# Kernel optimization log

Measured on AMD Instinct MI355X. Metric: run time of the kernel, lower is better.

Reference implementation:

```python
"""Hybrid parallel-branch decoder layer (Griffin-style gated merge of three token mixers).

Inputs:
  x         (BATCH, SEQ, D_MODEL)  residual stream
  mem       (BATCH, MEM_LEN, D_MODEL) fixed memory tokens
  positions (BATCH, SEQ) int32 absolute positions used by rotary embeddings
  per-layer parameters stacked along a leading DEPTH axis
Output:
  (BATCH, SEQ, D_MODEL)

Per layer: h = RMSNorm(x); one combined input projection of h is partitioned into
  branch A: DSA sparse attention (lightweight ReLU indexer -> top-k key gather) + SiLU gate path
  branch B: multi-head latent attention (low-rank q / kv, decoupled rotary key) + SiLU gate path
  branch M: 4-head cross-attention into the memory tokens + SiLU gate path
  three per-channel sigmoid merge gates (one per branch)
Each branch output * silu(gate path) is projected to D_MODEL, the branches are merged by
their sigmoid gates, and one output projection returns to the residual stream.
"""
import jax, jax.numpy as jnp
from jax import lax
import numpy as np

D_MODEL = 1024
BATCH = 8
SEQ = 2048
DEPTH = 1

MEM_LEN = 256
ROPE_THETA = 500000.0
EPS = 1e-6
NEG = -1e30
Q_BLOCK = 128
N_BRANCH = 3
BRANCH_WIDTH = 512
A_HEADS = 8
A_HEAD_DIM = 64
A_ROT = A_HEAD_DIM // 4
IDX_HEADS = 8
IDX_DIM = 64
TOPK_MAX = 256
B_HEADS = 8
B_NOPE = 64
B_ROPE = 32
B_VDIM = 64
B_QK = B_NOPE + B_ROPE
B_Q_RANK = 384
B_KV_RANK = 256
M_HEADS = 4
M_HEAD_DIM = 128

SPLITS = (
    A_HEADS * A_HEAD_DIM,
    A_HEADS * A_HEAD_DIM,
    A_HEADS * A_HEAD_DIM,
    IDX_HEADS * IDX_DIM,
    IDX_DIM,
    IDX_HEADS,
    BRANCH_WIDTH,
    B_Q_RANK,
    B_KV_RANK,
    B_ROPE,
    BRANCH_WIDTH,
    M_HEADS * M_HEAD_DIM,
    BRANCH_WIDTH,
    N_BRANCH * D_MODEL,
)
D_IN = (4 * A_HEADS * A_HEAD_DIM + IDX_DIM + IDX_HEADS + BRANCH_WIDTH
        + B_Q_RANK + B_KV_RANK + B_ROPE + BRANCH_WIDTH
        + M_HEADS * M_HEAD_DIM + BRANCH_WIDTH + N_BRANCH * D_MODEL)


def rms_norm(x, g):
    xf = x.astype(jnp.float32)
    y = xf * lax.rsqrt(jnp.mean(xf * xf, axis=-1, keepdims=True) + EPS)
    return (y * g.astype(jnp.float32)).astype(x.dtype)


def rope_tables(positions, rot_dim):
    inv_freq = ROPE_THETA ** (-(jnp.arange(0, rot_dim, 2, dtype=jnp.float32) / rot_dim))
    ang = positions.astype(jnp.float32)[..., None] * inv_freq
    return jnp.cos(ang), jnp.sin(ang)


def rotate(x, cos, sin):
    half = x.shape[-1] // 2
    x1 = x[..., :half].astype(jnp.float32)
    x2 = x[..., half:].astype(jnp.float32)
    return jnp.concatenate([x1 * cos - x2 * sin, x2 * cos + x1 * sin], axis=-1).astype(x.dtype)


def partial_rope(x, cos, sin):
    rd = 2 * cos.shape[-1]
    return jnp.concatenate([rotate(x[..., :rd], cos, sin), x[..., rd:]], axis=-1)


def to_blocks(t, nb):
    b = t.shape[0]
    return jnp.moveaxis(t.reshape((b, nb, Q_BLOCK) + t.shape[2:]), 1, 0)


def from_blocks(t):
    t = jnp.moveaxis(t, 0, 1)
    return t.reshape((t.shape[0], t.shape[1] * t.shape[2]) + t.shape[3:])


def dsa_attention(q, k, v, qi, ki, wi):
    """q,k,v (B,S,H,D); qi (B,S,HI,DI); ki (B,S,DI); wi (B,S,HI). Causal top-k sparse attention."""
    b, s, h, d = q.shape
    nb = s // Q_BLOCK
    topk = min(TOPK_MAX, s // 4)
    key_pos = jnp.arange(s)
    ki_f = ki.astype(jnp.float32)
    scale = d ** -0.5

    def one_block(args):
        qb, qib, wib, start = args
        q_pos = start + jnp.arange(Q_BLOCK)
        causal = key_pos[None, :] <= q_pos[:, None]
        dots = jnp.einsum('bqhc,bsc->bhqs', qib.astype(jnp.float32), ki_f) * (IDX_DIM ** -0.5)
        index = jnp.einsum('bhqs,bqh->bqs', jax.nn.relu(dots),
                           wib.astype(jnp.float32) * (IDX_HEADS ** -0.5))
        index = jnp.where(causal[None], index, NEG)
        _, idx = lax.top_k(index, topk)
        valid = idx <= q_pos[None, :, None]
        k_sel = jax.vmap(lambda kb, ib: kb[ib])(k, idx)
        v_sel = jax.vmap(lambda vb, ib: vb[ib])(v, idx)
        sc = jnp.einsum('bqhd,bqkhd->bhqk', qb, k_sel).astype(jnp.float32) * scale
        sc = jnp.where(valid[:, None], sc, NEG)
        p = jax.nn.softmax(sc, axis=-1).astype(v.dtype)
        return jnp.einsum('bhqk,bqkhd->bqhd', p, v_sel)

    starts = jnp.arange(nb) * Q_BLOCK
    out = lax.map(one_block, (to_blocks(q, nb), to_blocks(qi, nb), to_blocks(wi, nb), starts))
    return from_blocks(out)


def causal_attention(q, k, v):
    """Dense causal attention swept over 128-query blocks. q,k (B,S,H,Dq); v (B,S,H,Dv)."""
    b, s, h, dq = q.shape
    nb = s // Q_BLOCK
    key_pos = jnp.arange(s)
    scale = dq ** -0.5

    def one_block(args):
        qb, start = args
        q_pos = start + jnp.arange(Q_BLOCK)
        sc = jnp.einsum('bqhd,bkhd->bhqk', qb, k).astype(jnp.float32) * scale
        sc = jnp.where((key_pos[None, :] <= q_pos[:, None])[None, None], sc, NEG)
        p = jax.nn.softmax(sc, axis=-1).astype(v.dtype)
        return jnp.einsum('bhqk,bkhd->bqhd', p, v)

    starts = jnp.arange(nb) * Q_BLOCK
    return from_blocks(lax.map(one_block, (to_blocks(q, nb), starts)))


def setup_inputs(seed: int = 0) -> dict:
    key = jax.random.key(seed)
    ks = jax.random.split(key, 24)
    f32 = jnp.float32

    def w(k, shape, fan_in):
        return jax.random.normal(k, shape, f32) * (fan_in ** -0.5)

    def gain(k, shape):
        return 1.0 + 0.02 * jax.random.normal(k, shape, f32)

    x = jax.random.normal(ks[0], (BATCH, SEQ, D_MODEL), f32)
    mem = jax.random.normal(ks[1], (BATCH, MEM_LEN, D_MODEL), f32)
    offsets = jax.random.randint(ks[2], (BATCH, 1), 0, 4096, dtype=jnp.int32)
    positions = offsets + jnp.arange(SEQ, dtype=jnp.int32)[None, :]
    return {
        "x": x,
        "mem": mem,
        "positions": positions,
        "g_norm": gain(ks[3], (DEPTH, D_MODEL)),
        "w_in": w(ks[4], (DEPTH, D_MODEL, D_IN), D_MODEL),
        "g_qn_a": gain(ks[5], (DEPTH, A_HEAD_DIM)),
        "g_kn_a": gain(ks[6], (DEPTH, A_HEAD_DIM)),
        "g_cq": gain(ks[7], (DEPTH, B_Q_RANK)),
        "g_ckv": gain(ks[8], (DEPTH, B_KV_RANK)),
        "w_uq": w(ks[9], (DEPTH, B_Q_RANK, B_HEADS * B_QK), B_Q_RANK),
        "w_ukv": w(ks[10], (DEPTH, B_KV_RANK, B_HEADS * (B_NOPE + B_VDIM)), B_KV_RANK),
        "g_qn_b": gain(ks[11], (DEPTH, B_QK)),
        "g_kn_b": gain(ks[12], (DEPTH, B_QK)),
        "g_mem": gain(ks[13], (DEPTH, D_MODEL)),
        "w_mem_kv": w(ks[14], (DEPTH, D_MODEL, 2 * M_HEADS * M_HEAD_DIM), D_MODEL),
        "g_qn_m": gain(ks[15], (DEPTH, M_HEAD_DIM)),
        "g_kn_m": gain(ks[16], (DEPTH, M_HEAD_DIM)),
        "w_branch": w(ks[17], (DEPTH, N_BRANCH, BRANCH_WIDTH, D_MODEL), BRANCH_WIDTH),
        "w_out": w(ks[18], (DEPTH, D_MODEL, D_MODEL), D_MODEL),
    }


def reference(x, mem, positions, g_norm, w_in, g_qn_a, g_kn_a, g_cq, g_ckv, w_uq, w_ukv,
              g_qn_b, g_kn_b, g_mem, w_mem_kv, g_qn_m, g_kn_m, w_branch, w_out):
    b, s, _ = x.shape
    m_len = mem.shape[1]
    cos_a, sin_a = rope_tables(positions, A_ROT)
    cos_b, sin_b = rope_tables(positions, B_ROPE)
    split_at = [int(o) for o in np.cumsum(SPLITS)[:-1]]

    for layer in range(DEPTH):
        h = rms_norm(x, g_norm[layer])
        proj = h @ w_in[layer]
        (q_a, k_a, v_a, q_i, k_i, w_i, z_a, c_q, c_kv, k_rope, z_b, q_m, z_m,
         gate_logits) = jnp.split(proj, split_at, axis=-1)

        q_a = partial_rope(rms_norm(q_a.reshape(b, s, A_HEADS, A_HEAD_DIM), g_qn_a[layer]),
                           cos_a[:, :, None], sin_a[:, :, None])
        k_a = partial_rope(rms_norm(k_a.reshape(b, s, A_HEADS, A_HEAD_DIM), g_kn_a[layer]),
                           cos_a[:, :, None], sin_a[:, :, None])
        v_a = v_a.reshape(b, s, A_HEADS, A_HEAD_DIM)
        q_i = partial_rope(q_i.reshape(b, s, IDX_HEADS, IDX_DIM), cos_a[:, :, None], sin_a[:, :, None])
        k_i = partial_rope(k_i, cos_a, sin_a)
        o_a = dsa_attention(q_a, k_a, v_a, q_i, k_i, w_i)

        q_b = (rms_norm(c_q, g_cq[layer]) @ w_uq[layer]).reshape(b, s, B_HEADS, B_QK)
        kv_b = (rms_norm(c_kv, g_ckv[layer]) @ w_ukv[layer]).reshape(b, s, B_HEADS, B_NOPE + B_VDIM)
        k_nope, v_b = kv_b[..., :B_NOPE], kv_b[..., B_NOPE:]
        k_b = jnp.concatenate(
            [k_nope, jnp.broadcast_to(k_rope[:, :, None, :], (b, s, B_HEADS, B_ROPE))], axis=-1)
        q_b = rms_norm(q_b, g_qn_b[layer])
        k_b = rms_norm(k_b, g_kn_b[layer])
        q_b = jnp.concatenate(
            [q_b[..., :B_NOPE], rotate(q_b[..., B_NOPE:], cos_b[:, :, None], sin_b[:, :, None])], axis=-1)
        k_b = jnp.concatenate(
            [k_b[..., :B_NOPE], rotate(k_b[..., B_NOPE:], cos_b[:, :, None], sin_b[:, :, None])], axis=-1)
        o_b = causal_attention(q_b, k_b, v_b)

        kv_m = (rms_norm(mem, g_mem[layer]) @ w_mem_kv[layer]).reshape(b, m_len, 2, M_HEADS, M_HEAD_DIM)
        k_m = rms_norm(kv_m[:, :, 0], g_kn_m[layer])
        v_m = kv_m[:, :, 1]
        q_m = rms_norm(q_m.reshape(b, s, M_HEADS, M_HEAD_DIM), g_qn_m[layer])
        sc_m = jnp.einsum('bqhd,bmhd->bhqm', q_m, k_m).astype(jnp.float32) * (M_HEAD_DIM ** -0.5)
        p_m = jax.nn.softmax(sc_m, axis=-1).astype(v_m.dtype)
        o_m = jnp.einsum('bhqm,bmhd->bqhd', p_m, v_m)

        ys = jnp.stack([
            o_a.reshape(b, s, BRANCH_WIDTH) * jax.nn.silu(z_a),
            o_b.reshape(b, s, BRANCH_WIDTH) * jax.nn.silu(z_b),
            o_m.reshape(b, s, BRANCH_WIDTH) * jax.nn.silu(z_m),
        ], axis=0)
        branch = jnp.einsum('nbsw,nwd->nbsd', ys, w_branch[layer])
        gates = jax.nn.sigmoid(
            gate_logits.reshape(b, s, N_BRANCH, D_MODEL).astype(jnp.float32)).astype(x.dtype)
        merged = jnp.einsum('bsnd,nbsd->bsd', gates, branch)
        x = x + merged @ w_out[layer]
    return x
```

## Files before the change

kernel.hip:

```cpp
#include <hip/hip_runtime.h>
#include <cstdio>
#include <cstdint>
namespace pg8 {
#define PG8_LAS __attribute__((address_space(3)))
typedef unsigned short bf16_t;
typedef short bf16x8 __attribute__((ext_vector_type(8)));
typedef float f32x4 __attribute__((ext_vector_type(4)));
typedef unsigned u32x4 __attribute__((ext_vector_type(4)));
constexpr int BM = 256, BK = 64, HALF = 128, HTB = HALF * BK * 2  , STAGE_BYTES = 8 * HTB, NXCD = 8, WGM = 8;

__host__ __device__ __forceinline__ int lds_byte(int r, int c) { const int st = (r >> 4) * 2 + (c >> 5), rr = r & 15, cc = c & 31, ob = rr * 64 + cc * 2; return st * 1024 + (ob ^ (((ob >> 9) & 1) << 5)); }
__host__ __device__ __forceinline__ void stage_rc(int b, int& R, int& C) { const int st = b / 1024, sb = b % 1024, swz = sb ^ (((sb >> 9) & 1) << 5); R = (st >> 1) * 16 + swz / 64; C = (st & 1) * 32 + (swz % 64) / 2; }
__host__ __device__ __forceinline__ int perm32(int rho) { const int n = rho >> 4, i = rho & 15; return 8 * (i >> 2) + 4 * n + (i & 3); }

struct Unit { int pm, pn; };
struct Gemm { const bf16_t* A; const bf16_t* Bt; int M, N, K, lda; };

struct StaticOrder {
    int nM, nN, nwg, G, c;
    __host__ __device__ void init(int M, int N, int G_, int c_) { nM = M / BM; nN = N / BM; nwg = nM * nN; G = G_; c = c_; }
    __host__ __device__ bool next(int i, Unit& u) const {
        const long L = (long)i * G + c; if (L >= nwg) return false;
        int wgid = (int)L; { const int q = nwg / NXCD, r = nwg % NXCD, xcd = wgid % NXCD, off = wgid / NXCD; wgid = (xcd < r ? xcd * (q + 1) : r * (q + 1) + (xcd - r) * q) + off; }
        const int nig = WGM * nN, gid = wgid / nig, fm = gid * WGM, gsz = (nM - fm) < WGM ? (nM - fm) : WGM;
// ... 164 lines not shown
typedef unsigned short bf16;
typedef unsigned v4u __attribute__((ext_vector_type(4)));
typedef unsigned v2u __attribute__((ext_vector_type(2)));
typedef float f32x4 __attribute__((ext_vector_type(4)));
typedef float f32x16 __attribute__((ext_vector_type(16)));
typedef short bf16x8 __attribute__((ext_vector_type(8)));
typedef short s16x4 __attribute__((ext_vector_type(4)));
typedef float f32x2_t __attribute__((ext_vector_type(2)));
typedef __bf16 bf16x2_t __attribute__((ext_vector_type(2)));

constexpr int NB = 8, SEQ = 2048, DM = 1024, TT = NB * SEQ;
constexpr int DIN = 7912, NP = 7936;
constexpr int PP = 3840, NZG = 4096;
constexpr int MEML = 256;
constexpr float EPS = 1e-6f, NEGF = -1e30f;
constexpr int C_QA = 0, C_KA = 512, C_VA = 1024, C_QI = 1536, C_KI = 2048, C_WI = 2112, C_CQ = 2120, C_CKV = 2504, C_KR = 2760, C_QM = 2792, C_ZM = 3304;
constexpr int C_YA = C_QI, C_YB = C_CQ, C_YM = C_VA;
constexpr float SCALE_A = 0.18033688011112042f;
constexpr float SCALE_B = 0.14724444602590306f;
constexpr float SCALE_M = 0.12751743082459868f;
constexpr float SCALE_I = 0.04419417382415922f;

__constant__ float INVA[8] = {1.0f, 0.1939227432012558f, 0.03760603070259094f, 0.007292664609849453f, 0.0014142135623842478f, 0.00027424818836152554f, 5.3182957344688475e-05f, 1.0313385246263351e-05f};
__constant__ float INVB[16] = {1.0f, 0.44036659598350525f, 0.1939227432012558f, 0.08539710193872452f, 0.03760603070259094f, 0.016560440883040428f, 0.007292664609849453f, 0.0032114461064338684f, 0.0014142135623842478f, 0.0006227724370546639f, 0.00027424818836152554f, 0.00012076973507646471f, 5.3182957344688475e-05f, 2.34199997066753e-05f, 1.0313385246263351e-05f, 4.541670477919979e-06f};

constexpr size_t MiB = 1u << 20;
constexpr size_t WS_CTL = 0;
constexpr size_t WS_WIN = 1 * MiB;
constexpr size_t WS_WUQ = 17 * MiB;
constexpr size_t WS_WUKV = 18 * MiB;
constexpr size_t WS_WMEM = 19 * MiB;
constexpr size_t WS_WBR = 21 * MiB;
constexpr size_t WS_WOUT = 24 * MiB;
constexpr size_t WS_ROPEA = 26 * MiB;
constexpr size_t WS_ROPEB = 27 * MiB;
constexpr size_t WS_MN = 29 * MiB;
constexpr size_t WS_KVM = 33 * MiB;
constexpr size_t WS_VTM = 37 * MiB;
constexpr size_t WS_WI = 39 * MiB;
constexpr size_t WS_MASK = 40 * MiB;
constexpr size_t WS_H = 44 * MiB;
constexpr size_t WS_P = 76 * MiB;
constexpr size_t WS_QB = 196 * MiB;
constexpr size_t WS_KVB = 220 * MiB;
constexpr size_t WS_G1 = 196 * MiB;
constexpr size_t WS_END = 256 * MiB;
constexpr size_t DO_VTA = 0;
constexpr size_t DO_VTB = 16 * MiB;
constexpr size_t DO_KB = 32 * MiB;
constexpr size_t DO_G0 = 0;

constexpr int REP_P0 = 1, REP_PH = 1, REP_G1 = 1, REP_G2 = 1, REP_IDX = 1, REP_ATT = 1, REP_G4 = 1, REP_G5 = 1;
constexpr int REP_IDX1 = 1, REP_SEL = 1;
constexpr int EXTRA_SYNCS = 0, REP_TR = 1, DUMMY_POST1 = 0, DUMMY_POST2 = 0;
constexpr int LDS_BYTES = 147456;
constexpr int LDS_SLOT = LDS_BYTES - 64;

__device__ __forceinline__ unsigned pk2(float lo, float hi) { f32x2_t v = {lo, hi}; bf16x2_t b = __builtin_convertvector(v, bf16x2_t); return __builtin_bit_cast(unsigned, b); }
__device__ __forceinline__ float bflo(unsigned w) { return __uint_as_float(w << 16); }
__device__ __forceinline__ float bfhi(unsigned w) { return __uint_as_float(w & 0xffff0000u); }
__device__ __forceinline__ float bf1(bf16 b) { return __uint_as_float(((unsigned)b) << 16); }
#define UNPACK8(W_, V_) do { V_[0] = bflo((W_)[0]); V_[1] = bfhi((W_)[0]); V_[2] = bflo((W_)[1]); V_[3] = bfhi((W_)[1]); V_[4] = bflo((W_)[2]); V_[5] = bfhi((W_)[2]); V_[6] = bflo((W_)[3]); V_[7] = bfhi((W_)[3]); } while (0)
#define PACK8(V_) (v4u){pk2(V_[0], V_[1]), pk2(V_[2], V_[3]), pk2(V_[4], V_[5]), pk2(V_[6], V_[7])}
__device__ __forceinline__ float wave_sum(float v) {
#pragma unroll
    for (int o = 1; o < 64; o <<= 1) v += __shfl_xor(v, o);
    return v;
}
#define LDS_WAIT() asm volatile("s_waitcnt lgkmcnt(0)" ::: "memory")

__device__ __forceinline__ int win_src(int d) {
    if (d < 2120) return d;
    if (d < 2792) return d + 512;
    if (d < 3816) return d + 1024;
    if (d < 3840) return -1;
    if (d < 4352) return d - 3840 + 2120;
    if (d < 4864) return d - 4352 + 3304;
    return d - 4864 + 4840;
}
template <bool REMAP>
__device__ __forceinline__ void transpose_item(const float* W, int K, int N, int Npad, bf16* WT, LAS float* scr, int item, int lane) {
    const int nblk = Npad / 32, kb = item / nblk, nb = item % nblk, k0 = 64 * kb, n0 = 32 * nb;
    const int nn = REMAP ? win_src(n0 + (lane & 31)) : n0 + (lane & 31); const bool ok = nn >= 0 && nn < N;
#pragma unroll 8
    for (int i = 0; i < 32; ++i) { const int kk = 2 * i + (lane >> 5); scr[kk * 33 + (lane & 31)] = ok ? W[(size_t)(k0 + kk) * N + nn] : 0.f; }
    LDS_WAIT(); asm volatile("" ::: "memory");
    const int c = lane & 7;
#pragma unroll
    for (int j = 0; j < 4; ++j) { const int n = (lane >> 3) + 8 * j; const LAS float* s = scr + (8 * c) * 33 + n;
        v4u o; o.x = pk2(s[0 * 33], s[1 * 33]); o.y = pk2(s[2 * 33], s[3 * 33]); o.z = pk2(s[4 * 33], s[5 * 33]); o.w = pk2(s[6 * 33], s[7 * 33]);
        *(v4u*)(WT + (size_t)(n0 + n) * K + k0 + 8 * c) = o; }
    LDS_WAIT(); asm volatile("" ::: "memory");
}
__device__ __forceinline__ void rms_row_1024(const float* xrow, const float* g, bf16* orow, int lane) {
    const f32x4* xr = (const f32x4*)xrow + lane; const f32x4* gr = (const f32x4*)g + lane;
    f32x4 v[4]; float s = 0.f;
#pragma unroll
    for (int j = 0; j < 4; ++j) { v[j] = xr[64 * j]; s += (v[j].x * v[j].x + v[j].y * v[j].y) + (v[j].z * v[j].z + v[j].w * v[j].w); }
    const float rstd = 1.0f / sqrtf(wave_sum(s) * (1.f / 1024.f) + EPS);
    v2u* o8 = (v2u*)orow + lane;
#pragma unroll
    for (int j = 0; j < 4; ++j) { const f32x4 gg = gr[64 * j]; v2u w; w.x = pk2(v[j].x * rstd * gg.x, v[j].y * rstd * gg.y); w.y = pk2(v[j].z * rstd * gg.z, v[j].w * rstd * gg.w); o8[64 * j] = w; }
}

#define ROPE8(v, sub, c8, s8) do { _Pragma("unroll") for (int j_ = 0; j_ < 8; ++j_) { const float pv_ = __shfl_xor(v[j_], 1); \
        const float r0_ = v[j_] * c8[j_] - pv_ * s8[j_], r1_ = v[j_] * c8[j_] + pv_ * s8[j_]; v[j_] = (sub) == 0 ? r0_ : ((sub) == 1 ? r1_ : v[j_]); } } while (0)
// ... 174 lines not shown
                _Pragma("unroll") for (int i_ = 0; i_ < 4; ++i_) idx_[i_] = __builtin_fmaf(wq[h_], __builtin_fmaxf(a_[i_], 0.f), idx_[i_]); } \
            { const int k0_ = 16 * tile_ + 4 * g; LAS float* d_ = sc + n * SCP + k0_ + (k0_ >> 5); d_[0] = idx_[0]; d_[1] = idx_[1]; d_[2] = idx_[2]; d_[3] = idx_[3]; } } } } while (0)
        if (ngrp > 0) IDX_LOAD(0, 0);
        for (int gp = 0; gp < ngrp; gp += 2) {
            if (gp + 1 < ngrp) IDX_LOAD(1, gp + 1);
            IDX_COMP(0, gp);
            if (gp + 1 < ngrp) { if (gp + 2 < ngrp) IDX_LOAD(0, gp + 2); IDX_COMP(1, gp + 1); }
        }
#undef IDX_LOAD
#undef IDX_COMP
    }
    __syncthreads();
#pragma unroll 1
    for (int qq2 = 0; qq2 < 2 * REP_SEL; ++qq2) { const int qq = qq2 & 1;
        const int q = 2 * w + qq, t = t0 + q;
        unsigned* mrow = MASK + (size_t)(rowbase + t) * 64;
        const int nv = t - 32 * lane + 1;
        const unsigned valid = nv >= 32 ? 0xffffffffu : (nv <= 0 ? 0u : ((1u << nv) - 1u));
        if (t < 256) { mrow[lane] = valid; continue; }
        unsigned u[32];
        const LAS float* srow = sc + q * SCP + 33 * lane;
#pragma unroll
        for (int r = 0; r < 32; ++r) { const float v = srow[r]; u[r] = ((valid >> r) & 1u) ? ord_key(v) : 0u; }
#pragma unroll
        for (int si = 0; si < 5; ++si) { const int sft = 16 >> si;
            const unsigned msk = si == 0 ? 0x0000ffffu : (si == 1 ? 0x00ff00ffu : (si == 2 ? 0x0f0f0f0fu : (si == 3 ? 0x33333333u : 0x55555555u)));
#pragma unroll
            for (int k = 0; k < 32; ++k) if (!(k & sft)) { const unsigned tt = ((u[k] >> sft) ^ u[k + sft]) & msk; u[k + sft] ^= tt; u[k] ^= tt << sft; } }
        unsigned alive = valid, sel = 0u; int need = 256;
#pragma unroll
        for (int j = 31; j >= 0; --j) {
            const unsigned ones = alive & u[j];
            const unsigned cl = (unsigned)__popc(ones);
            int c = 0;
#pragma unroll
            for (int bt = 0; bt < 6; ++bt) c += __popcll(__ballot((cl >> bt) & 1u)) << bt;
            if (c >= need) { alive = ones; if (c == need) { sel |= ones; need = 0; break; } }
            else { need -= c; sel |= ones; alive &= ~u[j]; }
        }
        if (need > 0) {
            const int cnt = __popc(alive); int inc = cnt;
#pragma unroll
            for (int d = 1; d < 64; d <<= 1) { const int o = __shfl_up(inc, d); if (lane >= d) inc += o; }
            int k = need - (inc - cnt); k = k < 0 ? 0 : (k > cnt ? cnt : k);
            unsigned m = alive;
            for (int i = 0; i < k; ++i) { const unsigned low = m & (0u - m); sel |= low; m ^= low; }
        }
        mrow[lane] = sel;
    }
    __syncthreads();
}

__device__ __forceinline__ int crow(int r, int hi) { return (r & 3) + 8 * (r >> 2) + 4 * hi; }
template <int DQK, int DV, int MODE>
__device__ __forceinline__ void attn_unit(LAS unsigned char* lds, const bf16* Qb, int qpitch, const bf16* Kb, int kpitch, const bf16* VTb, int skv,
                                          const unsigned* maskb, const bf16* Zb, bf16* Ob, int q0) {
    constexpr int KP = DQK + 8, VP = 72;
    LAS bf16* Ks = (LAS bf16*)lds; LAS bf16* Vs = Ks + 64 * KP;
    constexpr int CPR = DQK / 8;
    constexpr int NCK = 64 * CPR, NCV = DV * 8;
    constexpr int RK = (NCK + 511) / 512, RV = (NCV + 511) / 512;
    constexpr int NKS = DQK / 16, NMT = DV / 32;
    int tid_ = threadIdx.x; asm volatile("" : "+v"(tid_));
    const int tid = tid_, lane = tid & 63, w = __builtin_amdgcn_readfirstlane(tid >> 6), r = lane & 31, hh = lane >> 5;
    const int NT = MODE == 0 ? skv / 64 : (q0 + 256) / 64;
    const int qlo = q0 + 32 * w;
    bf16x8 qf[NKS];
    { const bf16* qrow = Qb + (size_t)(qlo + r) * qpitch + 8 * hh;
#pragma unroll
      for (int ks = 0; ks < NKS; ++ks) qf[ks] = *(const bf16x8*)(qrow + 16 * ks); }
    f32x16 o[NMT];
#pragma unroll
    for (int mt = 0; mt < NMT; ++mt)
#pragma unroll
        for (int i = 0; i < 16; ++i) o[mt][i] = 0.f;
    float m_run = NEGF, l_run = 0.f;
    v4u kreg[RK], vreg[RV];
#define ATT_PREFETCH(tile_) do { \
        _Pragma("unroll") for (int i_ = 0; i_ < RK; ++i_) { const int c_ = tid + 512 * i_; if (c_ < NCK) { const int row_ = c_ / CPR, cc_ = c_ % CPR; kreg[i_] = *(const v4u*)(Kb + (size_t)(64 * (tile_) + row_) * kpitch + 8 * cc_); } } \
        _Pragma("unroll") for (int i_ = 0; i_ < RV; ++i_) { const int c_ = tid + 512 * i_; if (c_ < NCV) { const int d_ = c_ >> 3, cc_ = c_ & 7; vreg[i_] = *(const v4u*)(VTb + (size_t)d_ * skv + 64 * (tile_) + 8 * cc_); } } } while (0)
    ATT_PREFETCH(0);
    for (int tile = 0; tile < NT; ++tile) {
        __syncthreads();
#pragma unroll
        for (int i = 0; i < RK; ++i) { const int c = tid + 512 * i; if (c < NCK) { const int row = c / CPR, cc = c % CPR; *(LAS v4u*)(Ks + row * KP + 8 * cc) = kreg[i]; } }
#pragma unroll
        for (int i = 0; i < RV; ++i) { const int c = tid + 512 * i; if (c < NCV) { const int d = c >> 3, cc = c & 7; *(LAS v4u*)(Vs + d * VP + 8 * cc) = vreg[i]; } }
        __syncthreads();
        if (tile + 1 < NT) ATT_PREFETCH(tile + 1);
        if (MODE != 0 && 64 * tile > qlo + 31) continue;
        unsigned mw0 = 0u, mw1 = 0u;
        if (MODE == 2) { const v2u mm = *(const v2u*)(maskb + (size_t)(qlo + r) * 64 + 2 * tile); mw0 = mm.x >> (4 * hh); mw1 = mm.y >> (4 * hh); }
        f32x16 s0, s1;
#pragma unroll
        for (int i = 0; i < 16; ++i) { s0[i] = 0.f; s1[i] = 0.f; }
#pragma unroll
        for (int ks = 0; ks < NKS; ++ks) {
            const bf16x8 a0 = *(const LAS bf16x8*)(Ks + r * KP + 16 * ks + 8 * hh);
            const bf16x8 a1 = *(const LAS bf16x8*)(Ks + (32 + r) * KP + 16 * ks + 8 * hh);
            s0 = __builtin_amdgcn_mfma_f32_32x32x16_bf16(a0, qf[ks], s0, 0, 0, 0);
            s1 = __builtin_amdgcn_mfma_f32_32x32x16_bf16(a1, qf[ks], s1, 0, 0, 0);
        }
        if (MODE == 1) {
            if (64 * tile + 63 > qlo) { const int qg = qlo + r;
#pragma unroll
                for (int i = 0; i < 16; ++i) { const int key = 64 * tile + crow(i, hh); if (key > qg) s0[i] = NEGF; if (key + 32 > qg) s1[i] = NEGF; } }
        }
        if (MODE == 2) {
#pragma unroll
            for (int i = 0; i < 16; ++i) { const int bit = (i & 3) + 8 * (i >> 2); if (!((mw0 >> bit) & 1u)) s0[i] = NEGF; if (!((mw1 >> bit) & 1u)) s1[i] = NEGF; }
        }
        float mx = s0[0];
#pragma unroll
        for (int i = 1; i < 16; ++i) mx = __builtin_fmaxf(mx, s0[i]);
#pragma unroll
        for (int i = 0; i < 16; ++i) mx = __builtin_fmaxf(mx, s1[i]);
        mx = __builtin_fmaxf(mx, __shfl_xor(mx, 32));
        const float m_new = __builtin_fmaxf(m_run, mx);
        const float alpha = __builtin_amdgcn_exp2f(m_run - m_new);
        m_run = m_new;
        float ls = 0.f;
#pragma unroll
        for (int i = 0; i < 16; ++i) { s0[i] = __builtin_amdgcn_exp2f(s0[i] - m_new); s1[i] = __builtin_amdgcn_exp2f(s1[i] - m_new); ls += s0[i] + s1[i]; }
        l_run = l_run * alpha + ls;
#pragma unroll
        for (int mt = 0; mt < NMT; ++mt)
#pragma unroll
            for (int i = 0; i < 16; ++i) o[mt][i] *= alpha;
        v4u pf[2][2];
#pragma unroll
        for (int s = 0; s < 2; ++s) {
            pf[0][s] = (v4u){pk2(s0[8 * s], s0[8 * s + 1]), pk2(s0[8 * s + 2], s0[8 * s + 3]), pk2(s0[8 * s + 4], s0[8 * s + 5]), pk2(s0[8 * s + 6], s0[8 * s + 7])};
            pf[1][s] = (v4u){pk2(s1[8 * s], s1[8 * s + 1]), pk2(s1[8 * s + 2], s1[8 * s + 3]), pk2(s1[8 * s + 4], s1[8 * s + 5]), pk2(s1[8 * s + 6], s1[8 * s + 7])};
        }
#pragma unroll
        for (int mt = 0; mt < NMT; ++mt)
#pragma unroll
            for (int p = 0; p < 2; ++p)
#pragma unroll
                for (int s = 0; s < 2; ++s) {
                    const LAS bf16* vp = Vs + (32 * mt + r) * VP + 32 * p + 16 * s + 4 * hh;
                    const s16x4 lo = *(const LAS s16x4*)(vp), hi = *(const LAS s16x4*)(vp + 8);
                    const bf16x8 a = (bf16x8){lo[0], lo[1], lo[2], lo[3], hi[0], hi[1], hi[2], hi[3]};
                    o[mt] = __builtin_amdgcn_mfma_f32_32x32x16_bf16(a, __builtin_bit_cast(bf16x8, pf[p][s]), o[mt], 0, 0, 0);
                }
    }
#undef ATT_PREFETCH
    const float l_tot = l_run + __shfl_xor(l_run, 32);
    const float inv = 1.0f / l_tot;
    const size_t row = (size_t)(qlo + r);
#pragma unroll
    for (int mt = 0; mt < NMT; ++mt)
#pragma unroll
        for (int g4 = 0; g4 < 4; ++g4) {
            const int d = 32 * mt + 8 * g4 + 4 * hh;
            float ov[4];
#pragma unroll
            for (int i = 0; i < 4; ++i) ov[i] = o[mt][4 * g4 + i] * inv;
            if (Zb) { const v2u zw = *(const v2u*)(Zb + row * PP + d); const float z[4] = {bflo(zw.x), bfhi(zw.x), bflo(zw.y), bfhi(zw.y)};
#pragma unroll
                for (int i = 0; i < 4; ++i) ov[i] *= z[i] / (1.0f + __expf(-z[i])); }
            v2u ow; ow.x = pk2(ov[0], ov[1]); ow.y = pk2(ov[2], ov[3]);
            *(v2u*)(Ob + row * PP + d) = ow;
        }
}

__device__ __forceinline__ bf16* gate_row(bf16* G0, bf16* G1, size_t row) { return row < 8192 ? G0 + row * 3072 : G1 + (row - 8192) * 3072; }
struct EpiZG {
    static constexpr bool PERM = true, AFTER_DRAIN = false;
    bf16* P; bf16* G0; bf16* G1;
    __device__ __forceinline__ void operator()(const pg8::f32x4 (&acc)[2][2][4][2], const pg8::Unit& u, int wr, int wc, int fr, int fq) const {
        const int row0 = u.pm * 256 + wr * 64 + fr, cl = wc * 32 + 8 * fq;
        const bool isz = u.pn < 4;
        const int ycol = (u.pn < 2 ? C_YA : C_YB) + (u.pn & 1) * 256, gcol = (u.pn - 4) * 256;
#pragma unroll
        for (int ai = 0; ai < 2; ++ai)
#pragma unroll
            for (int m = 0; m < 4; ++m) { const size_t row = (size_t)(row0 + ai * 128 + m * 16);
#pragma unroll
                for (int bj = 0; bj < 2; ++bj) {
                    const pg8::f32x4 v0 = acc[ai][bj][m][0], v1 = acc[ai][bj][m][1];
                    float rr[8] = {v0[0], v0[1], v0[2], v0[3], v1[0], v1[1], v1[2], v1[3]};
                    if (isz) { bf16* dst = P + row * PP + ycol + cl + bj * 128; const v4u old = *(const v4u*)dst; float yv[8]; UNPACK8(old, yv);
#pragma unroll
                        for (int e = 0; e < 8; ++e) rr[e] = yv[e] * (rr[e] / (1.0f + __expf(-rr[e])));
                        *(v4u*)dst = PACK8(rr); }
                    else { bf16* dst = gate_row(G0, G1, row) + gcol + cl + bj * 128;
#pragma unroll
                        for (int e = 0; e < 8; ++e) rr[e] = 1.0f / (1.0f + __expf(-rr[e]));
                        *(v4u*)dst = PACK8(rr); } } }
    }
};
struct EpiMerge {
    static constexpr bool PERM = true, AFTER_DRAIN = false;
    bf16* Mg; bf16* G0; bf16* G1; int nbr;
    __device__ __forceinline__ void operator()(const pg8::f32x4 (&acc)[2][2][4][2], const pg8::Unit& u, int wr, int wc, int fr, int fq) const {
        const int row0 = u.pm * 256 + wr * 64 + fr, col0 = u.pn * 256 + wc * 32 + 8 * fq;
#pragma unroll
// ... 51 lines not shown
struct XcdBarrier {
    unsigned* bar; unsigned x;
    volatile LAS unsigned* st;
};

__device__ __forceinline__ XcdBarrier xcd_barrier_post(unsigned* bar, volatile LAS unsigned* st) {
    XcdBarrier b; b.bar = bar; b.x = xb_xcc_id(); b.st = st;
    if (threadIdx.x == 0) (void)xb_add(&bar[XB_XCNT(b.x)], 1u);
    return b;
}
__device__ __forceinline__ void xcd_barrier_complete(unsigned* bar, unsigned x, unsigned& nloc, unsigned& nx) {
    const unsigned G = gridDim.x * gridDim.y * gridDim.z;
    unsigned sum, cnt, mine, sp = 0u;
    for (;;) {
        sum = 0u; cnt = 0u; mine = 0u;
#pragma unroll
        for (unsigned j = 0; j < 16; ++j) { const unsigned c = xb_ld(&bar[XB_XCNT(j)]); sum += c; cnt += (c > 0u) ? 1u : 0u; mine = (j == x) ? c : mine; }
        if (sum == G) break;
        __builtin_amdgcn_s_sleep(1);
        if ((++sp & 255u) == 0u) { if (xb_ld(&bar[XB_TMO])) break; if (sp > XB_SPIN_CAP) { atomicAdd(&bar[XB_TMO], 1u); break; } }
    }
    nloc = mine > 0u ? mine : 1u; nx = cnt > 0u ? cnt : 1u;
}

__device__ __forceinline__ void xcd_barrier(const XcdBarrier& b) {
    asm volatile("s_waitcnt vmcnt(0)" ::: "memory");
    __syncthreads();
    if (threadIdx.x == 0) {
        unsigned* bar = b.bar;
        __builtin_amdgcn_s_waitcnt(0);
        unsigned nloc = b.st[0], nx = b.st[1];
        if (nloc == 0u) { xcd_barrier_complete(bar, b.x, nloc, nx); b.st[0] = nloc; b.st[1] = nx; }
        const unsigned old = xb_add(&bar[XB_XSUB(b.x)], 1u);
        const unsigned gen = old / nloc;
        if (old + 1u == (gen + 1u) * nloc) {
            __builtin_amdgcn_fence(__ATOMIC_RELEASE, "agent");
            asm volatile("s_waitcnt vmcnt(0)" ::: "memory");
            const unsigned og = xb_add(&bar[XB_TOP], 1u);
            const unsigned tg = og / nx;
            if (og + 1u == (tg + 1u) * nx) xb_add(&bar[XB_TOPGEN], 1u);
            else XB_SPIN(xb_ld(&bar[XB_TOPGEN]) == tg, bar);
            __builtin_amdgcn_fence(__ATOMIC_ACQUIRE, "agent");
            xb_add(&bar[XB_XGEN(b.x)], 1u);
            asm volatile("s_waitcnt vmcnt(0)" ::: "memory");
        } else {
            XB_SPIN(xb_ld(&bar[XB_XGEN(b.x)]) == gen, bar);
            __builtin_amdgcn_fence(__ATOMIC_ACQUIRE, "agent");
            asm volatile("s_waitcnt vmcnt(0)" ::: "memory");
        }
    }
    __syncthreads();
}

struct Args { const float* in[19]; const int* pos; float* out; unsigned char* ws; };
typedef const __attribute__((address_space(4))) Args* kargs_t;
#define PHASE_BEGIN \
    kargs_t ap_ = (kargs_t)__builtin_amdgcn_kernarg_segment_ptr(); asm volatile("" : "+s"(ap_)); \
    int tid = threadIdx.x; asm volatile("" : "+v"(tid)); \
    const int lane = tid & 63, wave = __builtin_amdgcn_readfirstlane(tid >> 6), G = gridDim.x, NGW = G * 8, gw = blockIdx.x * 8 + wave; \
    unsigned char* const ws = ap_->ws; unsigned char* const dob = (unsigned char*)ap_->out; const int* const pos = ap_->pos; float* const outp = ap_->out; unsigned* const ctl = (unsigned*)(ws + WS_CTL); \
    const float* const x = ap_->in[0]; const float* const mem = ap_->in[1]; \
    const float* const g_norm = ap_->in[3]; const float* const w_in = ap_->in[4]; const float* const g_qn_a = ap_->in[5]; const float* const g_kn_a = ap_->in[6]; \
    const float* const g_cq = ap_->in[7]; const float* const g_ckv = ap_->in[8]; const float* const w_uq = ap_->in[9]; const float* const w_ukv = ap_->in[10]; \
    const float* const g_qn_b = ap_->in[11]; const float* const g_kn_b = ap_->in[12]; const float* const g_mem = ap_->in[13]; const float* const w_mem_kv = ap_->in[14]; \
    const float* const g_qn_m = ap_->in[15]; const float* const g_kn_m = ap_->in[16]; const float* const w_branch = ap_->in[17]; const float* const w_out = ap_->in[18]; \
    bf16* const WinT = (bf16*)(ws + WS_WIN); bf16* const WuqT = (bf16*)(ws + WS_WUQ); bf16* const WukvT = (bf16*)(ws + WS_WUKV); bf16* const WmemT = (bf16*)(ws + WS_WMEM); \
    bf16* const WbrT = (bf16*)(ws + WS_WBR); bf16* const WoutT = (bf16*)(ws + WS_WOUT); \
    float* const ropeA = (float*)(ws + WS_ROPEA); float* const ropeB = (float*)(ws + WS_ROPEB); \
    bf16* const MN = (bf16*)(ws + WS_MN); bf16* const KVM = (bf16*)(ws + WS_KVM); bf16* const VTM = (bf16*)(ws + WS_VTM); \
    float* const WI = (float*)(ws + WS_WI); unsigned* const MASK = (unsigned*)(ws + WS_MASK); \
    bf16* const VTA = (bf16*)(dob + DO_VTA); bf16* const VTB = (bf16*)(dob + DO_VTB); bf16* const KB = (bf16*)(dob + DO_KB); \
    bf16* const Hh = (bf16*)(ws + WS_H); bf16* const MG = (bf16*)(ws + WS_H); bf16* const QB = (bf16*)(ws + WS_QB); \
    bf16* const KVB = (bf16*)(ws + WS_KVB); bf16* const GT0 = (bf16*)(dob + DO_G0); bf16* const GT1 = (bf16*)(ws + WS_G1); bf16* const P = (bf16*)(ws + WS_P); \
    (void)lane; (void)NGW; (void)gw; (void)ctl; \
    (void)pos; (void)outp; (void)x; (void)mem; (void)g_norm; (void)w_in; (void)g_qn_a; (void)g_kn_a; (void)g_cq; (void)g_ckv; (void)w_uq; (void)w_ukv; (void)g_qn_b; (void)g_kn_b; (void)g_mem; (void)w_mem_kv; \
    (void)g_qn_m; (void)g_kn_m; (void)w_branch; (void)w_out; (void)WinT; (void)WuqT; (void)WukvT; (void)WmemT; (void)WbrT; (void)WoutT; (void)ropeA; (void)ropeB; (void)MN; (void)KVM; (void)VTM; (void)WI; (void)MASK; \
    (void)VTA; (void)VTB; (void)Hh; (void)KB; (void)QB; (void)KVB; (void)MG; (void)GT0; (void)GT1; (void)P
#define GRID_BARRIER() do { kargs_t bp_ = (kargs_t)__builtin_amdgcn_kernarg_segment_ptr(); asm volatile("" : "+s"(bp_)); \
    XcdBarrier b_; b_.bar = (unsigned*)(bp_->ws + WS_CTL) + 4096; b_.x = xb_xcc_id(); b_.st = (volatile LAS unsigned*)(lds + LDS_BYTES - 32); xcd_barrier(b_); } while (0)

__global__ void __launch_bounds__(512, 2) fwd_kernel(Args a) {
    extern __shared__ __attribute__((aligned(16))) unsigned char lds_raw[];
    LAS unsigned char* const lds = (LAS unsigned char*)lds_raw;
    volatile LAS int* const slot = (volatile LAS int*)(lds + LDS_SLOT);
    if (threadIdx.x < 16) ((LAS unsigned*)(lds + LDS_BYTES - 64))[threadIdx.x] = 0u;
    __syncthreads();
    (void)xcd_barrier_post((unsigned*)(a.ws + WS_CTL) + 4096, (volatile LAS unsigned*)(lds + LDS_BYTES - 32));

    for (int rep = 0; rep < REP_P0; ++rep) { PHASE_BEGIN;
        LAS float* scr = (LAS float*)(lds + wave * 16384);
        constexpr int I_IN = 16 * (NP / 32), I_UQ = 6 * 24, I_UKV = 4 * 32, I_MEM = 16 * 32, I_BR = 8 * 32, I_OUT = 16 * 32;
        constexpr int NITEMS = I_IN + I_UQ + I_UKV + I_MEM + 3 * I_BR + I_OUT;
        for (int it = gw; it < NITEMS; it += NGW) {
            int r = it;
            if (r < I_IN) { transpose_item<true>(w_in, 1024, DIN, NP, WinT, scr, r, lane); continue; } r -= I_IN;
            if (r < I_UQ) { transpose_item<false>(w_uq, 384, 768, 768, WuqT, scr, r, lane); continue; } r -= I_UQ;
            if (r < I_UKV) { transpose_item<false>(w_ukv, 256, 1024, 1024, WukvT, scr, r, lane); continue; } r -= I_UKV;
            if (r < I_MEM) { transpose_item<false>(w_mem_kv, 1024, 1024, 1024, WmemT, scr, r, lane); continue; } r -= I_MEM;
            if (r < 3 * I_BR) { const int nb = r / I_BR; transpose_item<false>(w_branch + (size_t)nb * 512 * 1024, 512, 1024, 1024, WbrT + (size_t)nb * 1024 * 512, scr, r % I_BR, lane); continue; } r -= 3 * I_BR;
            transpose_item<false>(w_out, 1024, 1024, 1024, WoutT, scr, r, lane);
        }
        for (int idx = blockIdx.x * 512 + tid; idx < TT * 24; idx += G * 512) {
            const int t = idx / 24, i = idx % 24; const float pf = (float)pos[t];
            if (i < 8) { const float ang = pf * INVA[i]; ropeA[t * 16 + i] = cosf(ang); ropeA[t * 16 + 8 + i] = sinf(ang); }
            else { const int j = i - 8; const float ang = pf * INVB[j]; ropeB[t * 32 + j] = cosf(ang); ropeB[t * 32 + 16 + j] = sinf(ang); }
        }
// ... 15 lines not shown
        pg8::gemm_phase<pg8::EpiBf16<0>, pg8::StaticOrder, true, true>(lds, g, S, E);
    }
    GRID_BARRIER();
    { PHASE_BEGIN;
        for (int dp = 0; dp < DUMMY_POST1; ++dp)
            for (int m = gw; m < TT; m += NGW)
                post1_row(P + (size_t)m * PP, QB + (size_t)(m & 1023) * 4096, ropeA + (size_t)m * 16, g_qn_a, g_kn_a, g_cq, g_ckv, g_qn_m, (float*)KVB + (size_t)m * 8, lane);
        for (int m = gw; m < TT; m += NGW)
            post1_row(P + (size_t)m * PP, P + (size_t)m * PP, ropeA + (size_t)m * 16, g_qn_a, g_kn_a, g_cq, g_ckv, g_qn_m, WI + (size_t)m * 8, lane);
        for (int rt = 0; rt < REP_TR; ++rt)
        transpose_v(P, PP, C_VA, 64, 8, 64, SEQ, NB, VTA, gw, NGW, lane);
        for (int m = gw; m < NB * MEML; m += NGW) km_row(KVM + (size_t)m * 1024, g_kn_m, lane);
        for (int rt = 0; rt < REP_TR; ++rt)
        transpose_v(KVM, 1024, 512, 128, 4, 128, MEML, NB, VTM, gw, NGW, lane);
    }
    GRID_BARRIER();
    for (int rep = 0; rep < REP_G2; ++rep) { PHASE_BEGIN;
        pg8::Gemm g{P + C_CQ, WuqT, TT, 768, 384, PP}; pg8::StaticOrder S; S.init(TT, 768, G, (int)blockIdx.x);
        pg8::EpiBf16<0> E{QB, 768, nullptr, 0, 0, 1.f};
        pg8::gemm_phase<pg8::EpiBf16<0>, pg8::StaticOrder, true, true>(lds, g, S, E);
    }
    for (int rep = 0; rep < REP_G2; ++rep) { PHASE_BEGIN;
        pg8::Gemm g{P + C_CKV, WukvT, TT, 1024, 256, PP}; pg8::StaticOrder S; S.init(TT, 1024, G, (int)((blockIdx.x + 192) % G));
        pg8::EpiBf16<0> E{KVB, 1024, nullptr, 0, 0, 1.f};
        pg8::gemm_phase<pg8::EpiBf16<0>, pg8::StaticOrder, true, true>(lds, g, S, E);
    }
    for (int rep = 0; rep < REP_IDX; ++rep) { if (rep > 0) GRID_BARRIER();
        PHASE_BEGIN;
        unsigned* const q_idx = ctl + 64 * (0 + 4 * rep);
        for (;;) {
            const int u = next_unit(q_idx, slot);
            if (u >= NB * 128) break;
            const int tb = 127 - (u >> 3), bb = u & 7;
            indexer_unit((LAS float*)lds, P, WI, MASK, bb, tb);
        }
    }
    GRID_BARRIER();
    { PHASE_BEGIN;
        LAS float* scr = (LAS float*)(lds + wave * 8192);
        for (int dp = 0; dp < DUMMY_POST2; ++dp)
            for (int m = gw; m < TT; m += NGW)
                post2_row(QB + (size_t)m * 768, (bf16*)MASK + (size_t)(m & 1023) * 768, KVB + (size_t)m * 1024, P + (size_t)m * PP, (bf16*)MASK + (size_t)(1024 + (m & 1023)) * 768, ropeB + (size_t)m * 32, g_qn_b, g_kn_b, scr, lane);
        for (int m = gw; m < TT; m += NGW)
            post2_row(QB + (size_t)m * 768, QB + (size_t)m * 768, KVB + (size_t)m * 1024, P + (size_t)m * PP, KB + (size_t)m * 768, ropeB + (size_t)m * 32, g_qn_b, g_kn_b, scr, lane);
        for (int rt = 0; rt < REP_TR; ++rt)
        transpose_v(KVB, 1024, 64, 128, 8, 64, SEQ, NB, VTB, gw, NGW, lane);
    }
    GRID_BARRIER();
    for (int rep = 0; rep < REP_ATT; ++rep) { if (rep > 0) GRID_BARRIER();
        PHASE_BEGIN;
        unsigned* const q_att = ctl + 64 * (1 + 4 * rep);
        for (;;) {
            const int u = next_unit(q_att, slot);
            if (u >= 1536) break;
            if (u < 1024) {
                const int qb = 7 - (u >> 7), wi = u & 127, bh = wi & 63, bb = bh >> 3, h = bh & 7;
                const size_t r0 = (size_t)bb * SEQ;
                if (wi < 64) attn_unit<96, 64, 1>(lds, QB + r0 * 768 + h * 96, 768, KB + r0 * 768 + h * 96, 768, VTB + (size_t)((bb * 8 + h) * 64) * SEQ, SEQ, nullptr,
                                                  nullptr, P + r0 * PP + C_YB + h * 64, qb * 256);
                else attn_unit<64, 64, 2>(lds, P + r0 * PP + C_QA + h * 64, PP, P + r0 * PP + C_KA + h * 64, PP, VTA + (size_t)((bb * 8 + h) * 64) * SEQ, SEQ, MASK + r0 * 64,
                                          nullptr, P + r0 * PP + C_YA + h * 64, qb * 256);
            } else {
                const int v = u - 1024, vh = v & 1, qb = (v >> 1) & 7, bh = v >> 4, bb = bh >> 2, h = bh & 3;
                const size_t r0 = (size_t)bb * SEQ;
                attn_unit<128, 64, 0>(lds, P + r0 * PP + C_QM + h * 128, PP, KVM + (size_t)bb * MEML * 1024 + h * 128, 1024, VTM + (size_t)((bb * 4 + h) * 128 + vh * 64) * MEML, MEML, nullptr,
                                      P + r0 * PP + C_ZM + h * 128 + vh * 64, P + r0 * PP + C_YM + h * 128 + vh * 64, qb * 256);
            }
        }
    }
    GRID_BARRIER();
    for (int rep = 0; rep < 1; ++rep) { PHASE_BEGIN;
        pg8::Gemm g{Hh, WinT + (size_t)PP * 1024, TT, NZG, 1024, 1024}; pg8::StaticOrder S; S.init(TT, NZG, G, (int)blockIdx.x);
        EpiZG E{P, GT0, GT1};
        pg8::gemm_phase<EpiZG, pg8::StaticOrder, true, true>(lds, g, S, E);
    }
    GRID_BARRIER();
    for (int nbr = 0; nbr < 3 * REP_G4; ++nbr) { const int nb = nbr % 3; PHASE_BEGIN;
        pg8::Gemm g{P + (nb == 0 ? C_YA : (nb == 1 ? C_YB : C_YM)), WbrT + (size_t)nb * 1024 * 512, TT, 1024, 512, PP}; pg8::StaticOrder S; S.init(TT, 1024, G, (int)blockIdx.x);
        EpiMerge E{MG, GT0, GT1, nb};
        pg8::gemm_phase<EpiMerge, pg8::StaticOrder, true, true>(lds, g, S, E);
    }
    GRID_BARRIER();
    for (int rep = 0; rep < REP_G5; ++rep) { PHASE_BEGIN;
        pg8::Gemm g{MG, WoutT, TT, 1024, 1024, 1024}; pg8::StaticOrder S; S.init(TT, 1024, G, (int)blockIdx.x);
        EpiOut E{x, outp};
        pg8::gemm_phase<EpiOut, pg8::StaticOrder, true, true>(lds, g, S, E);
    }
}

extern "C" void kernel_launch(void* const* d_in, const int* in_sizes, int n_in, void* d_out, int out_size, void* d_ws, size_t ws_size, hipStream_t stream) {
    static int grid = 0;
    if (grid == 0) {
        if (n_in != 19 || out_size != TT * DM || ws_size < WS_END) { fprintf(stderr, "kernel_launch: unexpected problem (n_in %d, out %d, ws %zu); nothing launched\n", n_in, out_size, ws_size); grid = -1; return; }
        int dev = 0, cus = 0, per_cu = 0;
        if (hipGetDevice(&dev) != hipSuccess || hipDeviceGetAttribute(&cus, hipDeviceAttributeMultiprocessorCount, dev) != hipSuccess) { grid = -1; return; }
        if (hipFuncSetAttribute((const void*)fwd_kernel, hipFuncAttributeMaxDynamicSharedMemorySize, LDS_BYTES) != hipSuccess) { fprintf(stderr, "kernel_launch: hipFuncSetAttribute failed\n"); grid = -1; return; }
        if (hipOccupancyMaxActiveBlocksPerMultiprocessor(&per_cu, (const void*)fwd_kernel, 512, LDS_BYTES) != hipSuccess || per_cu < 1) { fprintf(stderr, "kernel_launch: occupancy query reports %d blocks per CU\n", per_cu); (void)hipGetLastError(); grid = -1; return; }
        grid = cus;
    }
    if (grid < 0) return;
    (void)hipMemsetAsync((char*)d_ws + WS_CTL, 0, 65536, stream);
    Args a{};
    for (int i = 0; i < 19; ++i) a.in[i] = (const float*)d_in[i];
    a.pos = (const int*)d_in[2]; a.out = (float*)d_out; a.ws = (unsigned char*)d_ws;
    hipLaunchKernelGGL(fwd_kernel, dim3(grid), dim3(512), LDS_BYTES, stream, a);
    const hipError_t e = hipPeekAtLastError();
    if (e != hipSuccess) fprintf(stderr, "kernel_launch: launch failed: %s (grid %d)\n", hipGetErrorString(e), grid);
}
```

Baseline: 948.2 us.

## Stage 128-key tiles in attention and merge memory-attention value halves

The attention unit now loads 128-key K/V tiles into LDS per barrier pair and processes them as two 64-key sub-tiles, halving the number of synchronisations and prefetch rounds per unit. The memory cross-attention now handles the full 128-wide value dimension in one unit instead of two 64-wide halves, so the Q·K scores are computed once rather than twice, and the unit count drops from 1536 to 1280. In exchange, each unit holds more registers (larger prefetch buffers and a doubled output accumulator for memory attention) and needs more LDS, which may lower occupancy. A strip-debug template parameter is also added but is off by default.

```diff
diff --git a/kernel.hip b/kernel.hip
--- a/kernel.hip
+++ b/kernel.hip
@@ -240,6 +240,7 @@
 
 constexpr int REP_P0 = 1, REP_PH = 1, REP_G1 = 1, REP_G2 = 1, REP_IDX = 1, REP_ATT = 1, REP_G4 = 1, REP_G5 = 1;
 constexpr int REP_IDX1 = 1, REP_SEL = 1;
+constexpr int ATT_STRIP = 0;
 constexpr int EXTRA_SYNCS = 0, REP_TR = 1, DUMMY_POST1 = 0, DUMMY_POST2 = 0;
 constexpr int LDS_BYTES = 147456;
 constexpr int LDS_SLOT = LDS_BYTES - 64;
@@ -520,18 +521,18 @@
 }
 
 __device__ __forceinline__ int crow(int r, int hi) { return (r & 3) + 8 * (r >> 2) + 4 * hi; }
-template <int DQK, int DV, int MODE>
+template <int DQK, int DV, int MODE, int STRIP = 0>
 __device__ __forceinline__ void attn_unit(LAS unsigned char* lds, const bf16* Qb, int qpitch, const bf16* Kb, int kpitch, const bf16* VTb, int skv,
                                           const unsigned* maskb, const bf16* Zb, bf16* Ob, int q0) {
-    constexpr int KP = DQK + 8, VP = 72;
-    LAS bf16* Ks = (LAS bf16*)lds; LAS bf16* Vs = Ks + 64 * KP;
+    constexpr int TK = 128, KP = DQK + 8, VP = TK + 8;
+    LAS bf16* Ks = (LAS bf16*)lds; LAS bf16* Vs = Ks + TK * KP;
     constexpr int CPR = DQK / 8;
-    constexpr int NCK = 64 * CPR, NCV = DV * 8;
+    constexpr int NCK = TK * CPR, NCV = DV * (TK / 8);
     constexpr int RK = (NCK + 511) / 512, RV = (NCV + 511) / 512;
     constexpr int NKS = DQK / 16, NMT = DV / 32;
     int tid_ = threadIdx.x; asm volatile("" : "+v"(tid_));
     const int tid = tid_, lane = tid & 63, w = __builtin_amdgcn_readfirstlane(tid >> 6), r = lane & 31, hh = lane >> 5;
-    const int NT = MODE == 0 ? skv / 64 : (q0 + 256) / 64;
+    const int NT = MODE == 0 ? skv / TK : (q0 + 256) / TK;
     const int qlo = q0 + 32 * w;
     bf16x8 qf[NKS];
     { const bf16* qrow = Qb + (size_t)(qlo + r) * qpitch + 8 * hh;
@@ -545,34 +546,42 @@
     float m_run = NEGF, l_run = 0.f;
     v4u kreg[RK], vreg[RV];
 #define ATT_PREFETCH(tile_) do { \
-        _Pragma("unroll") for (int i_ = 0; i_ < RK; ++i_) { const int c_ = tid + 512 * i_; if (c_ < NCK) { const int row_ = c_ / CPR, cc_ = c_ % CPR; kreg[i_] = *(const v4u*)(Kb + (size_t)(64 * (tile_) + row_) * kpitch + 8 * cc_); } } \
-        _Pragma("unroll") for (int i_ = 0; i_ < RV; ++i_) { const int c_ = tid + 512 * i_; if (c_ < NCV) { const int d_ = c_ >> 3, cc_ = c_ & 7; vreg[i_] = *(const v4u*)(VTb + (size_t)d_ * skv + 64 * (tile_) + 8 * cc_); } } } while (0)
-    ATT_PREFETCH(0);
+        _Pragma("unroll") for (int i_ = 0; i_ < RK; ++i_) { const int c_ = tid + 512 * i_; if (c_ < NCK) { const int row_ = c_ / CPR, cc_ = c_ % CPR; kreg[i_] = *(const v4u*)(Kb + (size_t)(TK * (tile_) + row_) * kpitch + 8 * cc_); } } \
+        _Pragma("unroll") for (int i_ = 0; i_ < RV; ++i_) { const int c_ = tid + 512 * i_; if (c_ < NCV) { const int d_ = c_ >> 4, cc_ = c_ & 15; vreg[i_] = *(const v4u*)(VTb + (size_t)d_ * skv + TK * (tile_) + 8 * cc_); } } } while (0)
+    if (STRIP != 2) ATT_PREFETCH(0);
     for (int tile = 0; tile < NT; ++tile) {
         __syncthreads();
+        if (STRIP != 2) {
 #pragma unroll
         for (int i = 0; i < RK; ++i) { const int c = tid + 512 * i; if (c < NCK) { const int row = c / CPR, cc = c % CPR; *(LAS v4u*)(Ks + row * KP + 8 * cc) = kreg[i]; } }
 #pragma unroll
-        for (int i = 0; i < RV; ++i) { const int c = tid + 512 * i; if (c < NCV) { const int d = c >> 3, cc = c & 7; *(LAS v4u*)(Vs + d * VP + 8 * cc) = vreg[i]; } }
+        for (int i = 0; i < RV; ++i) { const int c = tid + 512 * i; if (c < NCV) { const int d = c >> 4, cc = c & 15; *(LAS v4u*)(Vs + d * VP + 8 * cc) = vreg[i]; } }
+        }
         __syncthreads();
-        if (tile + 1 < NT) ATT_PREFETCH(tile + 1);
-        if (MODE != 0 && 64 * tile > qlo + 31) continue;
+        if (STRIP != 2 && tile + 1 < NT) ATT_PREFETCH(tile + 1);
+        __builtin_amdgcn_sched_barrier(0);
+        if (STRIP == 1) continue;
+#pragma unroll 1
+        for (int sub = 0; sub < 2; ++sub) {
+        const int t64 = 2 * tile + sub;
+        if (MODE != 0 && 64 * t64 > qlo + 31) continue;
+        const LAS bf16* Kc = Ks + 64 * sub * KP; const LAS bf16* Vc = Vs + 64 * sub;
         unsigned mw0 = 0u, mw1 = 0u;
-        if (MODE == 2) { const v2u mm = *(const v2u*)(maskb + (size_t)(qlo + r) * 64 + 2 * tile); mw0 = mm.x >> (4 * hh); mw1 = mm.y >> (4 * hh); }
+        if (MODE == 2) { const v2u mm = *(const v2u*)(maskb + (size_t)(qlo + r) * 64 + 2 * t64); mw0 = mm.x >> (4 * hh); mw1 = mm.y >> (4 * hh); }
         f32x16 s0, s1;
 #pragma unroll
         for (int i = 0; i < 16; ++i) { s0[i] = 0.f; s1[i] = 0.f; }
 #pragma unroll
         for (int ks = 0; ks < NKS; ++ks) {
-            const bf16x8 a0 = *(const LAS bf16x8*)(Ks + r * KP + 16 * ks + 8 * hh);
-            const bf16x8 a1 = *(const LAS bf16x8*)(Ks + (32 + r) * KP + 16 * ks + 8 * hh);
+            const bf16x8 a0 = *(const LAS bf16x8*)(Kc + r * KP + 16 * ks + 8 * hh);
+            const bf16x8 a1 = *(const LAS bf16x8*)(Kc + (32 + r) * KP + 16 * ks + 8 * hh);
             s0 = __builtin_amdgcn_mfma_f32_32x32x16_bf16(a0, qf[ks], s0, 0, 0, 0);
             s1 = __builtin_amdgcn_mfma_f32_32x32x16_bf16(a1, qf[ks], s1, 0, 0, 0);
         }
         if (MODE == 1) {
-            if (64 * tile + 63 > qlo) { const int qg = qlo + r;
-#pragma unroll
-                for (int i = 0; i < 16; ++i) { const int key = 64 * tile + crow(i, hh); if (key > qg) s0[i] = NEGF; if (key + 32 > qg) s1[i] = NEGF; } }
+            if (64 * t64 + 63 > qlo) { const int qg = qlo + r;
+#pragma unroll
+                for (int i = 0; i < 16; ++i) { const int key = 64 * t64 + crow(i, hh); if (key > qg) s0[i] = NEGF; if (key + 32 > qg) s1[i] = NEGF; } }
         }
         if (MODE == 2) {
 #pragma unroll
@@ -607,11 +616,12 @@
             for (int p = 0; p < 2; ++p)
 #pragma unroll
                 for (int s = 0; s < 2; ++s) {
-                    const LAS bf16* vp = Vs + (32 * mt + r) * VP + 32 * p + 16 * s + 4 * hh;
+                    const LAS bf16* vp = Vc + (32 * mt + r) * VP + 32 * p + 16 * s + 4 * hh;
                     const s16x4 lo = *(const LAS s16x4*)(vp), hi = *(const LAS s16x4*)(vp + 8);
                     const bf16x8 a = (bf16x8){lo[0], lo[1], lo[2], lo[3], hi[0], hi[1], hi[2], hi[3]};
                     o[mt] = __builtin_amdgcn_mfma_f32_32x32x16_bf16(a, __builtin_bit_cast(bf16x8, pf[p][s]), o[mt], 0, 0, 0);
                 }
+        }
     }
 #undef ATT_PREFETCH
     const float l_tot = l_run + __shfl_xor(l_run, 32);
@@ -769,6 +779,11 @@
     __syncthreads();
 }
 
+template <int DQK, int DV, int MODE>
+__device__ __forceinline__ void att_call(bool strip, LAS unsigned char* lds, const bf16* Qb, int qpitch, const bf16* Kb, int kpitch, const bf16* VTb, int skv, const unsigned* maskb, const bf16* Zb, bf16* Ob, int q0) {
+    if (ATT_STRIP != 0 && strip) attn_unit<DQK, DV, MODE, ATT_STRIP>(lds, Qb, qpitch, Kb, kpitch, VTb, skv, maskb, Zb, Ob, q0);
+    else attn_unit<DQK, DV, MODE, 0>(lds, Qb, qpitch, Kb, kpitch, VTb, skv, maskb, Zb, Ob, q0);
+}
 struct Args { const float* in[19]; const int* pos; float* out; unsigned char* ws; };
 typedef const __attribute__((address_space(4))) Args* kargs_t;
 #define PHASE_BEGIN \
@@ -890,19 +905,19 @@
         unsigned* const q_att = ctl + 64 * (1 + 4 * rep);
         for (;;) {
             const int u = next_unit(q_att, slot);
-            if (u >= 1536) break;
+            if (u >= 1280) break;
             if (u < 1024) {
                 const int qb = 7 - (u >> 7), wi = u & 127, bh = wi & 63, bb = bh >> 3, h = bh & 7;
                 const size_t r0 = (size_t)bb * SEQ;
-                if (wi < 64) attn_unit<96, 64, 1>(lds, QB + r0 * 768 + h * 96, 768, KB + r0 * 768 + h * 96, 768, VTB + (size_t)((bb * 8 + h) * 64) * SEQ, SEQ, nullptr,
+                if (wi < 64) att_call<96, 64, 1>(rep == 0 && REP_ATT > 1, lds, QB + r0 * 768 + h * 96, 768, KB + r0 * 768 + h * 96, 768, VTB + (size_t)((bb * 8 + h) * 64) * SEQ, SEQ, nullptr,
                                                   nullptr, P + r0 * PP + C_YB + h * 64, qb * 256);
-                else attn_unit<64, 64, 2>(lds, P + r0 * PP + C_QA + h * 64, PP, P + r0 * PP + C_KA + h * 64, PP, VTA + (size_t)((bb * 8 + h) * 64) * SEQ, SEQ, MASK + r0 * 64,
+                else att_call<64, 64, 2>(rep == 0 && REP_ATT > 1, lds, P + r0 * PP + C_QA + h * 64, PP, P + r0 * PP + C_KA + h * 64, PP, VTA + (size_t)((bb * 8 + h) * 64) * SEQ, SEQ, MASK + r0 * 64,
                                           nullptr, P + r0 * PP + C_YA + h * 64, qb * 256);
             } else {
-                const int v = u - 1024, vh = v & 1, qb = (v >> 1) & 7, bh = v >> 4, bb = bh >> 2, h = bh & 3;
+                const int v = u - 1024, qb = v & 7, bh = v >> 3, bb = bh >> 2, h = bh & 3;
                 const size_t r0 = (size_t)bb * SEQ;
-                attn_unit<128, 64, 0>(lds, P + r0 * PP + C_QM + h * 128, PP, KVM + (size_t)bb * MEML * 1024 + h * 128, 1024, VTM + (size_t)((bb * 4 + h) * 128 + vh * 64) * MEML, MEML, nullptr,
-                                      P + r0 * PP + C_ZM + h * 128 + vh * 64, P + r0 * PP + C_YM + h * 128 + vh * 64, qb * 256);
+                att_call<128, 128, 0>(rep == 0 && REP_ATT > 1, lds, P + r0 * PP + C_QM + h * 128, PP, KVM + (size_t)bb * MEML * 1024 + h * 128, 1024, VTM + (size_t)((bb * 4 + h) * 128) * MEML, MEML, nullptr,
+                                       P + r0 * PP + C_ZM + h * 128, P + r0 * PP + C_YM + h * 128, qb * 256);
             }
         }
     }
```

Result: no change. 938.4 us (-1.0%).
